# Kernel optimization log

Hardware: AMD Instinct MI355X
Metric: run time of the kernel (lower is better)

## Reference

```python
"""Hybrid decoder trunk: 2 layers of a parallel-branch hybrid block.

Per layer (pre-RMSNorm, plain residual adds):
  x += 1/2 * SwiGLU_a(RMSNorm(x))                         (macaron half-step FFN, before mixing)
  h  = RMSNorm(x); P = h @ W_in                           (ONE combined input projection)
  P -> [ret q | ret k | ret v | ret gate | swa q | swa k | swa v | mem q | branch-gate logits]
  branch A: chunkwise retention, 4 heads, per-head decay gamma_h = 1 - 2^(-5-h), xPos-style rotation
  branch B: sliding-window (128) GQA, 16 q heads / 2 kv heads, learned per-head sinks, NoPE, banded blocks
  branch C: cross-attention into 256 memory tokens, 4 heads, NoPE
  y = sum_b sigmoid(gate_b(h)) * (branch_b @ W_up_b);  x += y @ W_o   (ONE output projection)
  x += 1/2 * SwiGLU_b(RMSNorm(x))                         (macaron half-step FFN, after mixing)
Final RMSNorm.
Inputs: x (BATCH, SEQ, D_MODEL) f32, mem (BATCH, MEM_LEN, D_MODEL) f32, per-layer weights stacked on a leading DEPTH axis.
Output: (BATCH, SEQ, D_MODEL).
"""
import jax, jax.numpy as jnp
from jax import lax

D_MODEL = 1024
BATCH = 8
SEQ = 4096
DEPTH = 2

MEM_LEN = 256
EPS = 1e-6
ROPE_BASE = 10000.0
RET_HEADS = 4
RET_DK = 128
RET_DV = 256
RET_CHUNK = 128
SWA_Q_HEADS = 16
SWA_KV_HEADS = 2
SWA_HD = 64
SWA_WINDOW = 128
MEM_HEADS = 4
MEM_HD = 256
D_FF = 2816
N_BRANCH = 3

RET_QK_W = RET_HEADS * RET_DK
RET_V_W = RET_HEADS * RET_DV
SWA_Q_W = SWA_Q_HEADS * SWA_HD
SWA_KV_W = SWA_KV_HEADS * SWA_HD
MEM_Q_W = MEM_HEADS * MEM_HD
SPLITS = [RET_QK_W, RET_QK_W, RET_V_W, RET_V_W, SWA_Q_W, SWA_KV_W, SWA_KV_W, MEM_Q_W, N_BRANCH * D_MODEL]
IN_W = sum(SPLITS)
SPLIT_POINTS = [sum(SPLITS[:i + 1]) for i in range(len(SPLITS) - 1)]
NEG_INF = -1e30


def rmsnorm(x, g):
    xf = x.astype(jnp.float32)
    y = xf * lax.rsqrt(jnp.mean(xf * xf, axis=-1, keepdims=True) + EPS)
    return (y * g.astype(jnp.float32)).astype(x.dtype)


def swiglu(h, w1, w3, w2):
    return (jax.nn.silu(h @ w1) * (h @ w3)) @ w2


def rotary(x):
    S, d = x.shape[1], x.shape[-1]
    half = d // 2
    inv = ROPE_BASE ** (-jnp.arange(half, dtype=jnp.float32) / half)
    ang = jnp.arange(S, dtype=jnp.float32)[:, None] * inv[None, :]
    cos = jnp.cos(ang)[None, :, None, :]
    sin = jnp.sin(ang)[None, :, None, :]
    x1, x2 = x[..., :half], x[..., half:]
    return jnp.concatenate([x1 * cos - x2 * sin, x1 * sin + x2 * cos], axis=-1)


def retention(q, k, v):
    """Chunkwise-recurrent retention. q,k: (B,S,H,dk), v: (B,S,H,dv) -> (B,S,H,dv)."""
    out_dtype = v.dtype
    B, S, H, dk = q.shape
    dv = v.shape[-1]
    C = RET_CHUNK
    N = S // C
    f32 = jnp.float32
    log_g = jnp.log1p(-jnp.power(2.0, -5.0 - jnp.arange(H, dtype=f32)))
    q = rotary(q.astype(f32))
    k = rotary(k.astype(f32)) * (dk ** -0.5)
    v = v.astype(f32)
    qc = q.reshape(B, N, C, H, dk)
    kc = k.reshape(B, N, C, H, dk)
    vc = v.reshape(B, N, C, H, dv)
    i = jnp.arange(C, dtype=f32)
    diff = i[:, None] - i[None, :]
    intra_decay = jnp.where(diff[None] >= 0,
                            jnp.exp(jnp.maximum(diff, 0.0)[None] * log_g[:, None, None]), 0.0)
    s = jnp.einsum('bnchd,bnshd->bnhcs', qc, kc) * intra_decay
    intra = jnp.einsum('bnhcs,bnshe->bnche', s, vc)
    zeta = jnp.exp((C - 1 - i)[:, None] * log_g[None, :])
    xi = jnp.exp((i + 1)[:, None] * log_g[None, :])
    chunk_state = jnp.einsum('bnchd,bnche->bnhde', kc * zeta[..., None], vc)
    g_chunk = jnp.exp(C * log_g)[:, None, None]

    def step(R, st):
        return R * g_chunk + st, R

    _, prev = lax.scan(step, jnp.zeros((B, H, dk, dv), f32), jnp.moveaxis(chunk_state, 1, 0))
    prev = jnp.moveaxis(prev, 0, 1)
    cross = jnp.einsum('bnchd,bnhde->bnche', qc * xi[..., None], prev)
    return (intra + cross).reshape(B, S, H, dv).astype(out_dtype)


def sliding_window_attention(q, k, v, sinks):
    """Causal sliding-window GQA with per-head sinks in banded blocks.
    q: (B,S,Hq,hd), k,v: (B,S,Hkv,hd), sinks: (Hq,) -> (B,S,Hq*hd)."""
    B, S, Hq, hd = q.shape
    Hkv = k.shape[2]
    G = Hq // Hkv
    W = SWA_WINDOW
    N = S // W
    qb = q.reshape(B, N, W, Hkv, G, hd)
    kb = k.reshape(B, N, W, Hkv, hd)
    vb = v.reshape(B, N, W, Hkv, hd)
    pad = ((0, 0), (1, 0), (0, 0), (0, 0), (0, 0))
    kk = jnp.concatenate([jnp.pad(kb, pad)[:, :-1], kb], axis=2)
    vv = jnp.concatenate([jnp.pad(vb, pad)[:, :-1], vb], axis=2)
    s = jnp.einsum('bnqkgd,bnskd->bnkgqs', qb, kk,
                   preferred_element_type=jnp.float32) * (hd ** -0.5)
    qpos = jnp.arange(W)[:, None] + W
    kpos = jnp.arange(2 * W)[None, :]
    rel = qpos - kpos
    band = (rel >= 0) & (rel < W)
    first = (jnp.arange(N) == 0)[:, None, None] & (kpos < W)[None]
    valid = band[None] & ~first
    s = jnp.where(valid[None, :, None, None], s, NEG_INF)
    sink = sinks.astype(jnp.float32).reshape(Hkv, G)[None, None, :, :, None, None]
    m = jnp.maximum(jnp.max(s, axis=-1, keepdims=True), sink)
    p = jnp.exp(s - m)
    p = p / (jnp.sum(p, axis=-1, keepdims=True) + jnp.exp(sink - m))
    o = jnp.einsum('bnkgqs,bnskd->bnqkgd', p.astype(v.dtype), vv)
    return o.reshape(B, S, Hq * hd)


def memory_attention(q, mk, mv):
    """q: (B,S,H,d), mk,mv: (B,M,H,d) -> (B,S,H*d)."""
    B, S, H, d = q.shape
    s = jnp.einsum('bshd,bmhd->bhsm', q, mk, preferred_element_type=jnp.float32) * (d ** -0.5)
    p = jax.nn.softmax(s, axis=-1)
    o = jnp.einsum('bhsm,bmhd->bshd', p.astype(mv.dtype), mv)
    return o.reshape(B, S, H * d)


def setup_inputs(seed: int = 0) -> dict:
    key = jax.random.key(seed)
    ks = jax.random.split(key, 24)
    L, D, F = DEPTH, D_MODEL, D_FF

    def w(k, shape, fan_in):
        return jax.random.normal(k, shape, jnp.float32) * (fan_in ** -0.5)

    def gain(k, shape):
        return 1.0 + 0.02 * jax.random.normal(k, shape, jnp.float32)

    return {
        "x": jax.random.normal(ks[0], (BATCH, SEQ, D), jnp.float32),
        "mem": jax.random.normal(ks[1], (BATCH, MEM_LEN, D), jnp.float32),
        "norm_ffn1": gain(ks[2], (L, D)),
        "ffn1_w1": w(ks[3], (L, D, F), D),
        "ffn1_w3": w(ks[4], (L, D, F), D),
        "ffn1_w2": w(ks[5], (L, F, D), F),
        "norm_mix": gain(ks[6], (L, D)),
        "w_in": w(ks[7], (L, D, IN_W), D),
        "ret_gn": gain(ks[8], (L, RET_V_W)),
        "swa_sinks": 0.5 * jax.random.normal(ks[9], (L, SWA_Q_HEADS), jnp.float32),
        "norm_mem": gain(ks[10], (L, D)),
        "w_mem_kv": w(ks[11], (L, D, 2 * MEM_Q_W), D),
        "w_up_ret": w(ks[12], (L, RET_V_W, D), RET_V_W),
        "w_up_swa": w(ks[13], (L, SWA_Q_W, D), SWA_Q_W),
        "w_up_mem": w(ks[14], (L, MEM_Q_W, D), MEM_Q_W),
        "w_o": w(ks[15], (L, D, D), D),
        "norm_ffn2": gain(ks[16], (L, D)),
        "ffn2_w1": w(ks[17], (L, D, F), D),
        "ffn2_w3": w(ks[18], (L, D, F), D),
        "ffn2_w2": w(ks[19], (L, F, D), F),
        "norm_final": gain(ks[20], (D,)),
    }


def reference(x, mem, norm_ffn1, ffn1_w1, ffn1_w3, ffn1_w2, norm_mix, w_in, ret_gn, swa_sinks,
              norm_mem, w_mem_kv, w_up_ret, w_up_swa, w_up_mem, w_o, norm_ffn2, ffn2_w1,
              ffn2_w3, ffn2_w2, norm_final):
    B, S, D = x.shape
    for l in range(DEPTH):
        h = rmsnorm(x, norm_ffn1[l])
        x = x + 0.5 * swiglu(h, ffn1_w1[l], ffn1_w3[l], ffn1_w2[l])

        h = rmsnorm(x, norm_mix[l])
        proj = h @ w_in[l]
        rq, rk, rv, rg, sq, sk, sv, mq, gl = jnp.split(proj, SPLIT_POINTS, axis=-1)

        ret = retention(rq.reshape(B, S, RET_HEADS, RET_DK),
                        rk.reshape(B, S, RET_HEADS, RET_DK),
                        rv.reshape(B, S, RET_HEADS, RET_DV))
        ret = rmsnorm(ret, ret_gn[l].reshape(RET_HEADS, RET_DV))
        ret = ret.reshape(B, S, RET_V_W) * jax.nn.silu(rg)

        swa = sliding_window_attention(sq.reshape(B, S, SWA_Q_HEADS, SWA_HD),
                                       sk.reshape(B, S, SWA_KV_HEADS, SWA_HD),
                                       sv.reshape(B, S, SWA_KV_HEADS, SWA_HD),
                                       swa_sinks[l])

        mkv = rmsnorm(mem, norm_mem[l]) @ w_mem_kv[l]
        mk, mv = jnp.split(mkv, 2, axis=-1)
        mo = memory_attention(mq.reshape(B, S, MEM_HEADS, MEM_HD),
                              mk.reshape(B, MEM_LEN, MEM_HEADS, MEM_HD),
                              mv.reshape(B, MEM_LEN, MEM_HEADS, MEM_HD))

        gates = jax.nn.sigmoid(gl.reshape(B, S, N_BRANCH, D))
        merged = (gates[:, :, 0] * (ret @ w_up_ret[l])
                  + gates[:, :, 1] * (swa @ w_up_swa[l])
                  + gates[:, :, 2] * (mo @ w_up_mem[l]))
        x = x + merged @ w_o[l]

        h = rmsnorm(x, norm_ffn2[l])
        x = x + 0.5 * swiglu(h, ffn2_w1[l], ffn2_w3[l], ffn2_w2[l])
    return rmsnorm(x, norm_final)
```

## Files before the change

kernel.hip:

```cpp
#include <hip/hip_runtime.h>
#include <hip/hip_cooperative_groups.h>
#include <cstdio>
#include <cstdint>
namespace cg = cooperative_groups;

#ifndef MK_ONE_LAUNCH
#define MK_ONE_LAUNCH 1
#endif

#ifndef DBL_MASK
#define DBL_MASK 0
#endif
#ifndef PHMASK
#define PHMASK 0xffff
#endif
#define LAS __attribute__((address_space(3)))
typedef unsigned short bf16_t;
typedef short bf16x8 __attribute__((ext_vector_type(8)));
typedef short bf16x4 __attribute__((ext_vector_type(4)));
typedef float f32x4 __attribute__((ext_vector_type(4)));
typedef float f32x2 __attribute__((ext_vector_type(2)));
typedef unsigned u32x4 __attribute__((ext_vector_type(4)));
typedef unsigned u32x2 __attribute__((ext_vector_type(2)));

constexpr int T_ALL = 32768, DM = 1024, FF = 2816, INW = 8448, T_HALF = 16384, SEQ = 4096;
constexpr int C_RQ = 0, C_RK = 512, C_RV = 1024, C_RG = 2048, C_SQ = 3072, C_SK = 4096, C_SV = 4224, C_MQ = 4352, C_GL = 5376;
constexpr int LDS_PHASE = 143360, LDS_BYTES = LDS_PHASE + 16;
constexpr int NPL = 19, NPH = 2 * NPL + 1;

constexpr size_t SZ_W13 = (size_t)2 * FF * DM * 2, SZ_W2 = (size_t)DM * FF * 2;
constexpr size_t WS_W13A = 0, WS_W2A = WS_W13A + SZ_W13, WS_W13B = WS_W2A + SZ_W2, WS_W2B = WS_W13B + SZ_W13;
constexpr size_t WS_WIN = WS_W2B + SZ_W2, WS_WMKV = WS_WIN + (size_t)INW * DM * 2, WS_WUP = WS_WMKV + (size_t)2048 * DM * 2;
constexpr size_t WS_WO = WS_WUP + (size_t)3 * DM * DM * 2, WS_TAB = WS_WO + (size_t)DM * DM * 2;
constexpr size_t WS_MEMH = WS_TAB + (size_t)SEQ * 64 * 8, WS_MK = WS_MEMH + (size_t)2048 * DM * 2, WS_MVT = WS_MK + (size_t)2048 * DM * 2;
constexpr size_t WS_H = WS_MVT + (size_t)2048 * DM * 2, WS_TMP = WS_H + (size_t)T_ALL * DM * 2;
constexpr size_t WS_U = WS_TMP, WS_PROJ = WS_TMP, WS_ST = WS_PROJ + (size_t)T_HALF * INW * 2;
constexpr size_t WS_BAR = WS_ST + (size_t)512 * 32768 * 4;
constexpr size_t WS_END = WS_BAR + 16384;

struct Params {
    const float* in[21];
    float* out;
    unsigned char* ws;
};

__device__ __forceinline__ unsigned cvt_pk_bf16(float lo, float hi) { unsigned r; asm volatile("v_cvt_pk_bf16_f32 %0, %1, %2" : "=v"(r) : "v"(lo), "v"(hi)); return r; }
__device__ __forceinline__ bf16_t f2bf(float f) { return (bf16_t)(cvt_pk_bf16(f, 0.f) & 0xffffu); }
__device__ __forceinline__ float bf2f(unsigned b) { return __uint_as_float(b << 16); }
__device__ __forceinline__ float bflo(unsigned w) { return __uint_as_float(w << 16); }
__device__ __forceinline__ float bfhi(unsigned w) { return __uint_as_float(w & 0xffff0000u); }
__device__ __forceinline__ float wave_sum(float v) {
#pragma unroll
    for (int o = 1; o < 64; o <<= 1) v += __shfl_xor(v, o);
// ... 16 lines not shown
    int nM, nN, nwg, G, c, nZ;
    __device__ void init(int M, int N, int G_, int c_, int nZ_) { nM = M / BM; nN = N / BM; nwg = nM * nN; G = G_; c = c_; nZ = nZ_; }
    __device__ bool next(int i, Unit& u) const {
        int rnd = i, z = 0;
        if (nZ == 3) { rnd = i / 3; z = i - 3 * rnd; }
        u.z = z;
        const long L = (long)rnd * G + c; if (L >= nwg) return false;
        int wgid = (int)L; { const int q = nwg / NXCD, r = nwg % NXCD, xcd = wgid % NXCD, off = wgid / NXCD; wgid = (xcd < r ? xcd * (q + 1) : r * (q + 1) + (xcd - r) * q) + off; }
        const int nig = WGM * nN, gid = wgid / nig, fm = gid * WGM, gsz = (nM - fm) < WGM ? (nM - fm) : WGM;
        u.pm = fm + ((wgid % nig) % gsz); u.pn = (wgid % nig) / gsz; return true;
    }
};

struct EpiStore {
    static constexpr bool PERM = true;
    bf16_t* O; int ldc;
    __device__ __forceinline__ void operator()(const f32x4 (&acc)[2][2][4][2], const Unit& u, int wr, int wc, int fr, int fq) const {
        const int row0 = u.pm * BM + wr * 64 + fr, col0 = u.pn * BM + wc * 32 + 8 * fq;
#pragma unroll
        for (int ai = 0; ai < 2; ++ai)
#pragma unroll
            for (int m = 0; m < 4; ++m) { bf16_t* rowp = O + (size_t)(row0 + ai * HALF + m * 16) * ldc + col0;
#pragma unroll
                for (int bj = 0; bj < 2; ++bj) { const f32x4 v0 = acc[ai][bj][m][0], v1 = acc[ai][bj][m][1];
                    u32x4 w; w.x = cvt_pk_bf16(v0[0], v0[1]); w.y = cvt_pk_bf16(v0[2], v0[3]); w.z = cvt_pk_bf16(v1[0], v1[1]); w.w = cvt_pk_bf16(v1[2], v1[3]);
                    *(u32x4*)(rowp + bj * HALF) = w; } }
    }
};
struct EpiSwiglu {
    static constexpr bool PERM = true;
    bf16_t* U; int ldu;
    __device__ __forceinline__ void operator()(const f32x4 (&acc)[2][2][4][2], const Unit& u, int wr, int wc, int fr, int fq) const {
        const int row0 = u.pm * BM + wr * 64 + fr, col0 = u.pn * 128 + wc * 16 + 4 * fq;
#pragma unroll
        for (int ai = 0; ai < 2; ++ai)
#pragma unroll
            for (int m = 0; m < 4; ++m) { bf16_t* rowp = U + (size_t)(row0 + ai * HALF + m * 16) * ldu + col0;
#pragma unroll
                for (int bj = 0; bj < 2; ++bj) { const f32x4 a = acc[ai][bj][m][0], b = acc[ai][bj][m][1];
                    float r[4];
#pragma unroll
                    for (int j = 0; j < 4; ++j) r[j] = a[j] * sigmoidf_(a[j]) * b[j];
                    u32x2 w; w.x = cvt_pk_bf16(r[0], r[1]); w.y = cvt_pk_bf16(r[2], r[3]);
                    *(u32x2*)(rowp + bj * 64) = w; } }
    }
};
struct EpiResid {
    static constexpr bool PERM = false;
    const float* src; float* dst; int ld; float scale;
    __device__ __forceinline__ void operator()(const f32x4 (&acc)[2][2][4][2], const Unit& u, int wr, int wc, int fr, int fq) const {
        const int row0 = u.pm * BM + wr * 64 + fr, col0 = u.pn * BM + wc * 32 + 4 * fq;
#pragma unroll
        for (int ai = 0; ai < 2; ++ai)
#pragma unroll
            for (int m = 0; m < 4; ++m) { const size_t ro = (size_t)(row0 + ai * HALF + m * 16) * ld + col0;
#pragma unroll
                for (int bj = 0; bj < 2; ++bj)
#pragma unroll
                    for (int n = 0; n < 2; ++n) { const f32x4 s = *(const f32x4*)(src + ro + bj * HALF + n * 16);
                        *(f32x4*)(dst + ro + bj * HALF + n * 16) = s + acc[ai][bj][m][n] * scale; } }
    }
};
struct EpiGate {
    static constexpr bool PERM = true;
    bf16_t* Mg; const bf16_t* gl; int ldg;
    __device__ __forceinline__ void operator()(const f32x4 (&acc)[2][2][4][2], const Unit& u, int wr, int wc, int fr, int fq) const {
        const int row0 = u.pm * BM + wr * 64 + fr, col0 = u.pn * BM + wc * 32 + 8 * fq;
#pragma unroll
        for (int ai = 0; ai < 2; ++ai)
#pragma unroll
            for (int m = 0; m < 4; ++m) { const int row = row0 + ai * HALF + m * 16;
                bf16_t* mp = Mg + (size_t)row * 1024 + col0; const bf16_t* gp = gl + (size_t)row * ldg + u.z * 1024 + col0;
#pragma unroll
                for (int bj = 0; bj < 2; ++bj) { const f32x4 v0 = acc[ai][bj][m][0], v1 = acc[ai][bj][m][1];
                    const u32x4 g = *(const u32x4*)(gp + bj * HALF);
// ... 132 lines not shown
    u32x2* o8 = (u32x2*)orow + lane;
#pragma unroll
    for (int j = 0; j < 4; ++j) { const f32x4 gg = gr[64 * j]; u32x2 w; w.x = cvt_pk_bf16(v[j].x * rstd * gg.x, v[j].y * rstd * gg.y); w.y = cvt_pk_bf16(v[j].z * rstd * gg.z, v[j].w * rstd * gg.w); o8[64 * j] = w; }
}
__device__ __forceinline__ void rms_row_f32(const float* xrow, const float* g, float* orow, int lane) {
    const f32x4* xr = (const f32x4*)xrow + lane; const f32x4* gr = (const f32x4*)g + lane;
    f32x4 v[4]; float s = 0.f;
#pragma unroll
    for (int j = 0; j < 4; ++j) { v[j] = xr[64 * j]; s += (v[j].x * v[j].x + v[j].y * v[j].y) + (v[j].z * v[j].z + v[j].w * v[j].w); }
    const float rstd = rsqrtf(wave_sum(s) * (1.f / 1024.f) + 1e-6f);
    f32x4* o = (f32x4*)orow + lane;
#pragma unroll
    for (int j = 0; j < 4; ++j) { const f32x4 gg = gr[64 * j]; o[64 * j] = v[j] * rstd * gg; }
}

__device__ __forceinline__ void wt_item(const float* W, int K, int N, bf16_t* WT, int mode, int item, LAS float* scr, int lane) {
    const int nblk = N >> 5, kb = item / nblk, nb = item - kb * nblk, k0 = kb * 64, n0 = nb * 32;
#pragma unroll 16
    for (int i = 0; i < 32; ++i) { const int kk = 2 * i + (lane >> 5); scr[kk * 33 + (lane & 31)] = W[(size_t)(k0 + kk) * N + n0 + (lane & 31)]; }
    asm volatile("s_waitcnt lgkmcnt(0)" ::: "memory");
    const int c = lane & 7;
#pragma unroll
    for (int j = 0; j < 4; ++j) { const int n = (lane >> 3) + 8 * j, sn = n0 + n; const LAS float* q = scr + (8 * c) * 33 + n;
        const int dr = mode == 0 ? sn : (8 * (sn >> 2) + (sn & 3) + (mode == 2 ? 4 : 0));
        u32x4 o; o.x = cvt_pk_bf16(q[0 * 33], q[1 * 33]); o.y = cvt_pk_bf16(q[2 * 33], q[3 * 33]); o.z = cvt_pk_bf16(q[4 * 33], q[5 * 33]); o.w = cvt_pk_bf16(q[6 * 33], q[7 * 33]);
        *(u32x4*)(WT + (size_t)dr * K + k0 + 8 * c) = o; }
    asm volatile("s_waitcnt lgkmcnt(0)" ::: "memory");
}

__device__ __forceinline__ void rot16(const bf16_t* row, const f32x2* tabrow, int jg, float sc, unsigned (&y1)[8], unsigned (&y2)[8]) {
    const u32x4 a0 = *(const u32x4*)(row + jg * 16), a1 = *(const u32x4*)(row + jg * 16 + 8);
    const u32x4 b0 = *(const u32x4*)(row + 64 + jg * 16), b1 = *(const u32x4*)(row + 64 + jg * 16 + 8);
    const unsigned aw[8] = {a0.x, a0.y, a0.z, a0.w, a1.x, a1.y, a1.z, a1.w};
    const unsigned bw[8] = {b0.x, b0.y, b0.z, b0.w, b1.x, b1.y, b1.z, b1.w};
    const f32x4* tp = (const f32x4*)(tabrow + jg * 16);
#pragma unroll
    for (int i = 0; i < 8; ++i) {
        const f32x4 cs = tp[i];
        const float x1a = bflo(aw[i]), x1b = bfhi(aw[i]), x2a = bflo(bw[i]), x2b = bfhi(bw[i]);
        y1[i] = cvt_pk_bf16((x1a * cs.x - x2a * cs.y) * sc, (x1b * cs.z - x2b * cs.w) * sc);
// ... 191 lines not shown
    for (int i = 0; i < 4; ++i) {
        const int ch = tid + 512 * i, key = ch >> 3, part = ch & 7;
        u32x4 kv = (u32x4){0u, 0u, 0u, 0u}, vv = (u32x4){0u, 0u, 0u, 0u};
        if (n > 0 || key >= 128) { const bf16_t* r = proj + (tok0 + key - 128) * INW; kv = *(const u32x4*)(r + C_SK + kh * 64 + part * 8); vv = *(const u32x4*)(r + C_SV + kh * 64 + part * 8); }
        *(LAS u32x4*)(Ks + key * SKP + part * 8) = kv;
        const unsigned vw[4] = {vv.x, vv.y, vv.z, vv.w};
#pragma unroll
        for (int k = 0; k < 4; ++k) { const int d = part * 8 + 2 * k; Vt[d * SVP + key] = (bf16_t)(vw[k] & 0xffffu); Vt[(d + 1) * SVP + key] = (bf16_t)(vw[k] >> 16); }
    }
    __syncthreads();
    const int h = kh * 8 + wave; const float sink = sinks[h];
    for (int qt = 0; qt < 8; ++qt) {
        bf16_t* qrow = proj + (tok0 + 16 * qt + fr) * INW + C_SQ + h * 64;
        bf16x8 qf[2];
        qf[0] = *(const bf16x8*)(qrow + 8 * fq); qf[1] = *(const bf16x8*)(qrow + 32 + 8 * fq);
        f32x4 s[16];
#pragma unroll
        for (int t = 0; t < 16; ++t) { s[t] = (f32x4){0.f, 0.f, 0.f, 0.f};
#pragma unroll
            for (int ks = 0; ks < 2; ++ks) { const bf16x8 a = *(const LAS bf16x8*)(Ks + (16 * t + fr) * SKP + 32 * ks + 8 * fq); s[t] = mfma16(a, qf[ks], s[t]); } }
        const int c = 16 * qt + fr; float mx = sink;
#pragma unroll
        for (int t = 0; t < 16; ++t)
#pragma unroll
            for (int j = 0; j < 4; ++j) { const int kpos = 16 * t + 4 * fq + j; const bool valid = (kpos > c) && (kpos <= c + 128) && (n > 0 || kpos >= 128);
                const float v = valid ? s[t][j] * 0.125f : -1e30f; s[t][j] = v; mx = fmaxf(mx, v); }
        mx = fmaxf(mx, __shfl_xor(mx, 16)); mx = fmaxf(mx, __shfl_xor(mx, 32));
        float sum = 0.f;
#pragma unroll
        for (int t = 0; t < 16; ++t)
#pragma unroll
            for (int j = 0; j < 4; ++j) { const float pv = __expf(s[t][j] - mx); s[t][j] = pv; sum += pv; }
        sum += __shfl_xor(sum, 16); sum += __shfl_xor(sum, 32);
        sum += __expf(sink - mx);
        const float inv = 1.0f / sum;
        f32x4 o[4];
#pragma unroll
        for (int dt = 0; dt < 4; ++dt) o[dt] = (f32x4){0.f, 0.f, 0.f, 0.f};
#pragma unroll
        for (int k2 = 0; k2 < 8; ++k2) {
            u32x4 pw; pw.x = cvt_pk_bf16(s[2 * k2][0], s[2 * k2][1]); pw.y = cvt_pk_bf16(s[2 * k2][2], s[2 * k2][3]); pw.z = cvt_pk_bf16(s[2 * k2 + 1][0], s[2 * k2 + 1][1]); pw.w = cvt_pk_bf16(s[2 * k2 + 1][2], s[2 * k2 + 1][3]);
            const bf16x8 pf = __builtin_bit_cast(bf16x8, pw);
#pragma unroll
            for (int dt = 0; dt < 4; ++dt) {
                const u32x2 v0 = *(const LAS u32x2*)(Vt + (16 * dt + fr) * SVP + 32 * k2 + 4 * fq), v1 = *(const LAS u32x2*)(Vt + (16 * dt + fr) * SVP + 32 * k2 + 16 + 4 * fq);
                const bf16x8 a = __builtin_bit_cast(bf16x8, ((u32x4){v0.x, v0.y, v1.x, v1.y}));
                o[dt] = mfma16(a, pf, o[dt]);
            }
        }
#pragma unroll
        for (int dt = 0; dt < 4; ++dt) if (!dry) *(u32x2*)(qrow + 16 * dt + 4 * fq) = (u32x2){cvt_pk_bf16(o[dt][0] * inv, o[dt][1] * inv), cvt_pk_bf16(o[dt][2] * inv, o[dt][3] * inv)};
    }
    __syncthreads();
}

constexpr int MP = 264;
__device__ __forceinline__ void mem_item(bf16_t* proj, const bf16_t* mk, const bf16_t* mvT, int bglob0, int item, LAS unsigned char* lds, int tid, int dry) {
    const int wave = tid >> 6, lane = tid & 63, fr = lane & 15, fq = lane >> 4;
    const int qt = item & 31, h = (item >> 5) & 3, bl = item >> 7, b = bglob0 + bl;
    const size_t tok0 = (size_t)bl * SEQ + qt * 128;
// ... 115 lines not shown

__device__ __forceinline__ void run_phase(const Params& p, int ph, LAS unsigned char* lds, int dry) {
    int tid = threadIdx.x; asm volatile("" : "+v"(tid));
    const int lane = tid & 63, wave = tid >> 6;
    int G = gridDim.x, cu = blockIdx.x; asm volatile("" : "+s"(G), "+s"(cu));
    const int gw = cu * 8 + wave, ngw = G * 8;
    unsigned char* ws = p.ws; asm volatile("" : "+s"(ws));
    float* X = p.out; asm volatile("" : "+s"(X));
    const float* xin = p.in[0]; asm volatile("" : "+s"(xin));
    bf16_t* Hb = (bf16_t*)(ws + WS_H);
    if ((PHMASK & 1) && ph == NPH - 1) {
        for (int r = gw; r < T_ALL; r += ngw) rms_row_f32(X + (size_t)r * DM, p.in[20], X + (size_t)r * DM, lane);
        return;
    }
    const int l = ph / NPL, k = ph - l * NPL;
    if ((PHMASK & 2) && k == 0) {
        const size_t oFF = (size_t)l * DM * FF, oDD = (size_t)l * DM * DM;
        constexpr int I_F = 16 * 88, I_IN = 16 * 264, I_MKV = 16 * 64, I_DD = 16 * 32;
        constexpr int NIT = 6 * I_F + I_IN + I_MKV + 4 * I_DD;
        LAS float* scr = (LAS float*)(lds + wave * 8704);
        for (int it = gw; it < NIT; it += ngw) {
            int r = it;
            if (r < I_F) { wt_item(p.in[3] + oFF, DM, FF, (bf16_t*)(ws + WS_W13A), 1, r, scr, lane); continue; } r -= I_F;
            if (r < I_F) { wt_item(p.in[4] + oFF, DM, FF, (bf16_t*)(ws + WS_W13A), 2, r, scr, lane); continue; } r -= I_F;
            if (r < I_F) { wt_item(p.in[5] + oFF, FF, DM, (bf16_t*)(ws + WS_W2A), 0, r, scr, lane); continue; } r -= I_F;
            if (r < I_F) { wt_item(p.in[17] + oFF, DM, FF, (bf16_t*)(ws + WS_W13B), 1, r, scr, lane); continue; } r -= I_F;
            if (r < I_F) { wt_item(p.in[18] + oFF, DM, FF, (bf16_t*)(ws + WS_W13B), 2, r, scr, lane); continue; } r -= I_F;
            if (r < I_F) { wt_item(p.in[19] + oFF, FF, DM, (bf16_t*)(ws + WS_W2B), 0, r, scr, lane); continue; } r -= I_F;
            if (r < I_IN) { wt_item(p.in[7] + (size_t)l * DM * INW, DM, INW, (bf16_t*)(ws + WS_WIN), 0, r, scr, lane); continue; } r -= I_IN;
            if (r < I_MKV) { wt_item(p.in[11] + (size_t)l * DM * 2048, DM, 2048, (bf16_t*)(ws + WS_WMKV), 0, r, scr, lane); continue; } r -= I_MKV;
            if (r < I_DD) { wt_item(p.in[12] + oDD, DM, DM, (bf16_t*)(ws + WS_WUP), 0, r, scr, lane); continue; } r -= I_DD;
            if (r < I_DD) { wt_item(p.in[13] + oDD, DM, DM, (bf16_t*)(ws + WS_WUP) + (size_t)DM * DM, 0, r, scr, lane); continue; } r -= I_DD;
            if (r < I_DD) { wt_item(p.in[14] + oDD, DM, DM, (bf16_t*)(ws + WS_WUP) + (size_t)2 * DM * DM, 0, r, scr, lane); continue; } r -= I_DD;
            wt_item(p.in[15] + oDD, DM, DM, (bf16_t*)(ws + WS_WO), 0, r, scr, lane);
        }
        const float* xs = (l == 0) ? xin : (const float*)X;
        for (int r = gw; r < T_ALL; r += ngw) rms_row_bf16(xs + (size_t)r * DM, p.in[2] + l * DM, Hb + (size_t)r * DM, lane);
        for (int r = gw; r < 2048; r += ngw) rms_row_bf16(p.in[1] + (size_t)r * DM, p.in[10] + l * DM, (bf16_t*)(ws + WS_MEMH) + (size_t)r * DM, lane);
        if (l == 0) {
            f32x2* tab = (f32x2*)(ws + WS_TAB);
            for (int i = cu * 512 + tid; i < SEQ * 64; i += G * 512) {
                const int pos = i >> 6, j = i & 63;
                const float inv = exp2f(-(float)j * (13.287712379549449f / 64.f));
                const float ang = (float)pos * inv;
                double rr = (double)ang * 0.15915494309189535; rr -= rint(rr);
                const float rf = (float)rr;
                tab[i] = (f32x2){__builtin_amdgcn_cosf(rf), __builtin_amdgcn_sinf(rf)};
            }
        }
        return;
    }
    if ((PHMASK & 4) && (k == 1 || k == 17)) {
        pg8::Gemm g; g.A = Hb; g.Bt = (const bf16_t*)(ws + (k == 1 ? WS_W13A : WS_W13B)); g.M = T_ALL; g.N = 2 * FF; g.K = DM; g.lda = DM; g.zoff0 = g.zoff1 = g.zoff2 = 0; g.zB = 0;
        pg8::Order S; S.init(g.M, g.N, G, cu, 1);
        pg8::EpiSwiglu E; E.U = (bf16_t*)(ws + WS_U); E.ldu = FF;
        pg8::gemm_phase(lds, g, S, E, tid);
        if ((PHMASK & 8) && k == 1) {
            pg8::Gemm g2; g2.A = (const bf16_t*)(ws + WS_MEMH); g2.Bt = (const bf16_t*)(ws + WS_WMKV); g2.M = 2048; g2.N = 2048; g2.K = DM; g2.lda = DM; g2.zoff0 = g2.zoff1 = g2.zoff2 = 0; g2.zB = 0;
            pg8::Order S2; S2.init(2048, 2048, G, (cu + 128) % G, 1);
            pg8::EpiMkv E2; E2.mk = (bf16_t*)(ws + WS_MK); E2.mvT = (bf16_t*)(ws + WS_MVT);
            pg8::gemm_phase(lds, g2, S2, E2, tid);
        }
        return;
    }
    if ((PHMASK & 16) && (k == 2 || k == 18 || k == 9 || k == 15)) {
        pg8::Gemm g; pg8::EpiResid E; g.zoff0 = g.zoff1 = g.zoff2 = 0; g.zB = 0; g.N = DM; E.ld = DM;
        if (k == 2 || k == 18) {
            g.A = (const bf16_t*)(ws + WS_U); g.Bt = (const bf16_t*)(ws + (k == 2 ? WS_W2A : WS_W2B)); g.M = T_ALL; g.K = FF; g.lda = FF;
            E.src = (l == 0 && k == 2 && !dry) ? xin : (const float*)X; E.dst = X; E.scale = dry ? 0.f : 0.5f;
        } else {
            const int half = (k == 9) ? 0 : 1;
            g.A = Hb + (size_t)half * T_HALF * DM; g.Bt = (const bf16_t*)(ws + WS_WO); g.M = T_HALF; g.K = DM; g.lda = DM;
            E.src = X + (size_t)half * T_HALF * DM; E.dst = X + (size_t)half * T_HALF * DM; E.scale = dry ? 0.f : 1.0f;
        }
        pg8::Order S; S.init(g.M, g.N, G, cu, 1);
        pg8::gemm_phase(lds, g, S, E, tid);
        return;
    }
    if ((PHMASK & 32) && (k == 3 || k == 16)) {
        const float* g3 = p.in[6]; asm volatile("" : "+s"(g3)); const float* g16 = p.in[16]; asm volatile("" : "+s"(g16));
        const float* gg = (k == 3 ? g3 : g16) + l * DM;
        for (int r = gw; r < T_ALL; r += ngw) rms_row_bf16(X + (size_t)r * DM, gg, Hb + (size_t)r * DM, lane);
        return;
    }
    const int half = (k - 4) / 6, s = (k - 4) - 6 * half;
    bf16_t* proj = (bf16_t*)(ws + WS_PROJ);
    float* states = (float*)(ws + WS_ST);
    const f32x2* tab = (const f32x2*)(ws + WS_TAB);
    if ((PHMASK & 64) && s == 0) {
        pg8::Gemm g; g.A = Hb + (size_t)half * T_HALF * DM; g.Bt = (const bf16_t*)(ws + WS_WIN); g.M = T_HALF; g.N = INW; g.K = DM; g.lda = DM; g.zoff0 = g.zoff1 = g.zoff2 = 0; g.zB = 0;
        pg8::Order S; S.init(g.M, g.N, G, cu, 1);
        pg8::EpiStore E; E.O = proj; E.ldc = INW;
        pg8::gemm_phase(lds, g, S, E, tid);
        return;
    }
    if (s == 1) {
        if (PHMASK & 128) for (int it = cu; it < 512; it += G) ret_state_item(proj, tab, states, it, lds, tid);
        if (PHMASK & 256) for (int it = cu; it < 256; it += G) swa_item(proj, p.in[9] + l * 16, it, lds, tid, dry);
        if (PHMASK & 512) for (int it = cu; it < 512; it += G) mem_item(proj, (const bf16_t*)(ws + WS_MK), (const bf16_t*)(ws + WS_MVT), half * 4, it, lds, tid, dry);
        return;
    }
    if ((PHMASK & 1024) && s == 2) { ret_scan(states, cu * 512 + tid, G * 512, dry); return; }
    if ((PHMASK & 2048) && s == 3) {
        for (int it = cu; it < 512; it += G) ret_out_item(proj, tab, states, p.in[8] + l * 1024, it, lds, tid, dry);
        return;
    }
    if ((PHMASK & 4096) && s == 4) {
        pg8::Gemm g; g.A = proj; g.Bt = (const bf16_t*)(ws + WS_WUP); g.M = T_HALF; g.N = DM; g.K = DM; g.lda = INW; g.zoff0 = C_RG; g.zoff1 = C_SQ; g.zoff2 = C_MQ; g.zB = (long)DM * DM;
        pg8::Order S; S.init(g.M, g.N, G, cu, 3);
        pg8::EpiGate E; E.Mg = Hb + (size_t)half * T_HALF * DM; E.gl = proj + C_GL; E.ldg = INW;
        pg8::gemm_phase(lds, g, S, E, tid);
        return;
    }
}

__global__ __launch_bounds__(512, 2) void mega(Params p, int ph_lo, int ph_hi) {
    extern __shared__ __attribute__((aligned(16))) unsigned char shm[];
    LAS unsigned char* lds = (LAS unsigned char*)shm;
    cg::grid_group grid = cg::this_grid();
    volatile LAS unsigned* st = (volatile LAS unsigned*)(lds + LDS_PHASE);
    if (threadIdx.x == 0) { st[0] = 0u; st[1] = 0u; st[2] = 0u; st[3] = 0u; }
    __syncthreads();
    const XcdBarrier xb = xcd_barrier_post((unsigned*)(p.ws + WS_BAR), st);
    for (int ph = ph_lo; ph < ph_hi; ++ph) {
        int nrep = 1;
#if DBL_MASK
        { const int kk = (ph == NPH - 1) ? 19 : ph % NPL; nrep += (DBL_MASK >> kk) & 1; }
#endif
        for (int rep = 0; rep < nrep; ++rep) { int dry = rep; asm volatile("" : "+s"(dry)); run_phase(p, ph, lds, dry); if (rep + 1 < nrep) __syncthreads(); }
        if (ph + 1 < ph_hi) { if (ph == ph_lo) grid.sync(); else xcd_barrier(xb); }
    }
}

extern "C" void kernel_launch(void* const* d_in, const int* in_sizes, int n_in, void* d_out, int out_size, void* d_ws, size_t ws_size, hipStream_t stream) {
    static int grid = 0;
    if (grid == 0) {
        if (n_in != 21 || out_size != T_ALL * DM || ws_size < WS_END) { fprintf(stderr, "kernel_launch: unexpected shapes (n_in %d out %d ws %zu need %zu)\n", n_in, out_size, ws_size, (size_t)WS_END); grid = -1; return; }
        int dev = 0, cus = 0, per_cu = 0;
        if (hipGetDevice(&dev) != hipSuccess || hipDeviceGetAttribute(&cus, hipDeviceAttributeMultiprocessorCount, dev) != hipSuccess) { grid = -1; return; }
        if (hipFuncSetAttribute((const void*)mega, hipFuncAttributeMaxDynamicSharedMemorySize, LDS_BYTES) != hipSuccess) { fprintf(stderr, "kernel_launch: hipFuncSetAttribute failed\n"); grid = -1; return; }
        if (hipOccupancyMaxActiveBlocksPerMultiprocessor(&per_cu, (const void*)mega, 512, LDS_BYTES) != hipSuccess || per_cu < 1) { fprintf(stderr, "kernel_launch: occupancy query says %d\n", per_cu); per_cu = 1; }
        (void)hipGetLastError();
        grid = cus;
    }
    if (grid <= 0) return;
// ... 14 lines not shown
```

Measured before the change: 5.772 ms.

## Fold RMSNorm gains into weights and fuse row-norm into GEMM epilogues

The RMSNorm gain vectors are now multiplied into the transposed bf16 weights during conversion. The residual GEMM epilogues now emit a bf16 copy of x plus per-tile partial sums of squares, and the downstream GEMM epilogues apply the rsqrt scale. This removes the standalone RMSNorm phases, cuts the phase count per layer and removes their grid barriers. It also merges the two W_o half-GEMMs into one full-size phase, moves the memory K/V GEMM onto a subset of CUs during the first input projection, and trims sliding-window scores to the 9 band tiles instead of 16. The main risk is slightly different rounding, since normalization now happens after the bf16 matmul, and a large new workspace buffer that aliases the temp area.

After: 5.611 ms. 2.8% less time.

```diff
diff --git a/kernel.hip b/kernel.hip
--- a/kernel.hip
+++ b/kernel.hip
@@ -26,7 +26,7 @@
 constexpr int T_ALL = 32768, DM = 1024, FF = 2816, INW = 8448, T_HALF = 16384, SEQ = 4096;
 constexpr int C_RQ = 0, C_RK = 512, C_RV = 1024, C_RG = 2048, C_SQ = 3072, C_SK = 4096, C_SV = 4224, C_MQ = 4352, C_GL = 5376;
 constexpr int LDS_PHASE = 143360, LDS_BYTES = LDS_PHASE + 16;
-constexpr int NPL = 19, NPH = 2 * NPL + 1;
+constexpr int NPL = 16, NPH = 2 * NPL + 1;
 
 constexpr size_t SZ_W13 = (size_t)2 * FF * DM * 2, SZ_W2 = (size_t)DM * FF * 2;
 constexpr size_t WS_W13A = 0, WS_W2A = WS_W13A + SZ_W13, WS_W13B = WS_W2A + SZ_W2, WS_W2B = WS_W13B + SZ_W13;
@@ -36,7 +36,9 @@
 constexpr size_t WS_H = WS_MVT + (size_t)2048 * DM * 2, WS_TMP = WS_H + (size_t)T_ALL * DM * 2;
 constexpr size_t WS_U = WS_TMP, WS_PROJ = WS_TMP, WS_ST = WS_PROJ + (size_t)T_HALF * INW * 2;
 constexpr size_t WS_BAR = WS_ST + (size_t)512 * 32768 * 4;
-constexpr size_t WS_END = WS_BAR + 16384;
+constexpr size_t WS_SSQ = WS_BAR + 16384;
+constexpr size_t WS_END = WS_SSQ + (size_t)3 * T_ALL * 16;
+constexpr size_t WS_XB3 = WS_TMP + (size_t)192 * 1024 * 1024;
 
 struct Params {
     const float* in[21];
@@ -83,30 +85,42 @@
 
 struct EpiStore {
     static constexpr bool PERM = true;
-    bf16_t* O; int ldc;
+    bf16_t* O; int ldc; const float* ssq;
     __device__ __forceinline__ void operator()(const f32x4 (&acc)[2][2][4][2], const Unit& u, int wr, int wc, int fr, int fq) const {
         const int row0 = u.pm * BM + wr * 64 + fr, col0 = u.pn * BM + wc * 32 + 8 * fq;
+        f32x4 q4[2][4];
 #pragma unroll
         for (int ai = 0; ai < 2; ++ai)
 #pragma unroll
+            for (int m = 0; m < 4; ++m) q4[ai][m] = *(const f32x4*)(ssq + (size_t)(row0 + ai * HALF + m * 16) * 4);
+#pragma unroll
+        for (int ai = 0; ai < 2; ++ai)
+#pragma unroll
             for (int m = 0; m < 4; ++m) { bf16_t* rowp = O + (size_t)(row0 + ai * HALF + m * 16) * ldc + col0;
-#pragma unroll
-                for (int bj = 0; bj < 2; ++bj) { const f32x4 v0 = acc[ai][bj][m][0], v1 = acc[ai][bj][m][1];
+                const float rs = rsqrtf(((q4[ai][m].x + q4[ai][m].y) + (q4[ai][m].z + q4[ai][m].w)) * (1.f / 1024.f) + 1e-6f);
+#pragma unroll
+                for (int bj = 0; bj < 2; ++bj) { const f32x4 v0 = acc[ai][bj][m][0] * rs, v1 = acc[ai][bj][m][1] * rs;
                     u32x4 w; w.x = cvt_pk_bf16(v0[0], v0[1]); w.y = cvt_pk_bf16(v0[2], v0[3]); w.z = cvt_pk_bf16(v1[0], v1[1]); w.w = cvt_pk_bf16(v1[2], v1[3]);
                     *(u32x4*)(rowp + bj * HALF) = w; } }
     }
 };
 struct EpiSwiglu {
     static constexpr bool PERM = true;
-    bf16_t* U; int ldu;
+    bf16_t* U; int ldu; const float* ssq;
     __device__ __forceinline__ void operator()(const f32x4 (&acc)[2][2][4][2], const Unit& u, int wr, int wc, int fr, int fq) const {
         const int row0 = u.pm * BM + wr * 64 + fr, col0 = u.pn * 128 + wc * 16 + 4 * fq;
+        f32x4 q4[2][4];
 #pragma unroll
         for (int ai = 0; ai < 2; ++ai)
 #pragma unroll
+            for (int m = 0; m < 4; ++m) q4[ai][m] = *(const f32x4*)(ssq + (size_t)(row0 + ai * HALF + m * 16) * 4);
+#pragma unroll
+        for (int ai = 0; ai < 2; ++ai)
+#pragma unroll
             for (int m = 0; m < 4; ++m) { bf16_t* rowp = U + (size_t)(row0 + ai * HALF + m * 16) * ldu + col0;
-#pragma unroll
-                for (int bj = 0; bj < 2; ++bj) { const f32x4 a = acc[ai][bj][m][0], b = acc[ai][bj][m][1];
+                const float rs = rsqrtf(((q4[ai][m].x + q4[ai][m].y) + (q4[ai][m].z + q4[ai][m].w)) * (1.f / 1024.f) + 1e-6f);
+#pragma unroll
+                for (int bj = 0; bj < 2; ++bj) { const f32x4 a = acc[ai][bj][m][0] * rs, b = acc[ai][bj][m][1] * rs;
                     float r[4];
 #pragma unroll
                     for (int j = 0; j < 4; ++j) r[j] = a[j] * sigmoidf_(a[j]) * b[j];
@@ -116,18 +130,25 @@
 };
 struct EpiResid {
     static constexpr bool PERM = false;
-    const float* src; float* dst; int ld; float scale;
+    const float* src; float* dst; bf16_t* xb; float* ssq; int ld; float scale; LAS float* red;
     __device__ __forceinline__ void operator()(const f32x4 (&acc)[2][2][4][2], const Unit& u, int wr, int wc, int fr, int fq) const {
         const int row0 = u.pm * BM + wr * 64 + fr, col0 = u.pn * BM + wc * 32 + 4 * fq;
 #pragma unroll
         for (int ai = 0; ai < 2; ++ai)
 #pragma unroll
-            for (int m = 0; m < 4; ++m) { const size_t ro = (size_t)(row0 + ai * HALF + m * 16) * ld + col0;
+            for (int m = 0; m < 4; ++m) { const int row = row0 + ai * HALF + m * 16; const size_t ro = (size_t)row * ld + col0; float ss = 0.f;
 #pragma unroll
                 for (int bj = 0; bj < 2; ++bj)
 #pragma unroll
-                    for (int n = 0; n < 2; ++n) { const f32x4 s = *(const f32x4*)(src + ro + bj * HALF + n * 16);
-                        *(f32x4*)(dst + ro + bj * HALF + n * 16) = s + acc[ai][bj][m][n] * scale; } }
+                    for (int n = 0; n < 2; ++n) { const f32x4 v = *(const f32x4*)(src + ro + bj * HALF + n * 16) + acc[ai][bj][m][n] * scale;
+                        *(f32x4*)(dst + ro + bj * HALF + n * 16) = v;
+                        *(u32x2*)(xb + ro + bj * HALF + n * 16) = (u32x2){cvt_pk_bf16(v[0], v[1]), cvt_pk_bf16(v[2], v[3])};
+                        ss += (v[0] * v[0] + v[1] * v[1]) + (v[2] * v[2] + v[3] * v[3]); }
+                ss += __shfl_xor(ss, 16); ss += __shfl_xor(ss, 32);
+                if (fq == 0) red[(ai * HALF + wr * 64 + m * 16 + fr) * 4 + wc] = ss; }
+        asm volatile("s_waitcnt lgkmcnt(0)" ::: "memory"); __builtin_amdgcn_s_barrier(); asm volatile("" ::: "memory");
+        const int t = (wr * 4 + wc) * 64 + fq * 16 + fr;
+        if (t < 256) { const f32x4 q = *(const LAS f32x4*)(red + t * 4); ssq[(size_t)(u.pm * BM + t) * 4 + u.pn] = (q.x + q.y) + (q.z + q.w); }
     }
 };
 struct EpiGate {
@@ -290,16 +311,18 @@
     for (int j = 0; j < 4; ++j) { const f32x4 gg = gr[64 * j]; o[64 * j] = v[j] * rstd * gg; }
 }
 
-__device__ __forceinline__ void wt_item(const float* W, int K, int N, bf16_t* WT, int mode, int item, LAS float* scr, int lane) {
+__device__ __forceinline__ void wt_item(const float* W, int K, int N, bf16_t* WT, int mode, int item, LAS float* scr, int lane, const float* gain) {
     const int nblk = N >> 5, kb = item / nblk, nb = item - kb * nblk, k0 = kb * 64, n0 = nb * 32;
 #pragma unroll 16
     for (int i = 0; i < 32; ++i) { const int kk = 2 * i + (lane >> 5); scr[kk * 33 + (lane & 31)] = W[(size_t)(k0 + kk) * N + n0 + (lane & 31)]; }
     asm volatile("s_waitcnt lgkmcnt(0)" ::: "memory");
     const int c = lane & 7;
+    f32x4 ga = (f32x4){1.f, 1.f, 1.f, 1.f}, gb = ga;
+    if (gain) { ga = *(const f32x4*)(gain + k0 + 8 * c); gb = *(const f32x4*)(gain + k0 + 8 * c + 4); }
 #pragma unroll
     for (int j = 0; j < 4; ++j) { const int n = (lane >> 3) + 8 * j, sn = n0 + n; const LAS float* q = scr + (8 * c) * 33 + n;
         const int dr = mode == 0 ? sn : (8 * (sn >> 2) + (sn & 3) + (mode == 2 ? 4 : 0));
-        u32x4 o; o.x = cvt_pk_bf16(q[0 * 33], q[1 * 33]); o.y = cvt_pk_bf16(q[2 * 33], q[3 * 33]); o.z = cvt_pk_bf16(q[4 * 33], q[5 * 33]); o.w = cvt_pk_bf16(q[6 * 33], q[7 * 33]);
+        u32x4 o; o.x = cvt_pk_bf16(q[0 * 33] * ga.x, q[1 * 33] * ga.y); o.y = cvt_pk_bf16(q[2 * 33] * ga.z, q[3 * 33] * ga.w); o.z = cvt_pk_bf16(q[4 * 33] * gb.x, q[5 * 33] * gb.y); o.w = cvt_pk_bf16(q[6 * 33] * gb.z, q[7 * 33] * gb.w);
         *(u32x4*)(WT + (size_t)dr * K + k0 + 8 * c) = o; }
     asm volatile("s_waitcnt lgkmcnt(0)" ::: "memory");
 }
@@ -521,23 +544,28 @@
         bf16_t* qrow = proj + (tok0 + 16 * qt + fr) * INW + C_SQ + h * 64;
         bf16x8 qf[2];
         qf[0] = *(const bf16x8*)(qrow + 8 * fq); qf[1] = *(const bf16x8*)(qrow + 32 + 8 * fq);
-        f32x4 s[16];
-#pragma unroll
-        for (int t = 0; t < 16; ++t) { s[t] = (f32x4){0.f, 0.f, 0.f, 0.f};
-#pragma unroll
-            for (int ks = 0; ks < 2; ++ks) { const bf16x8 a = *(const LAS bf16x8*)(Ks + (16 * t + fr) * SKP + 32 * ks + 8 * fq); s[t] = mfma16(a, qf[ks], s[t]); } }
+        f32x4 s[10];
+#pragma unroll
+        for (int r = 0; r < 9; ++r) { s[r] = (f32x4){0.f, 0.f, 0.f, 0.f};
+#pragma unroll
+            for (int ks = 0; ks < 2; ++ks) { const bf16x8 a = *(const LAS bf16x8*)(Ks + (16 * (qt + r) + fr) * SKP + 32 * ks + 8 * fq); s[r] = mfma16(a, qf[ks], s[r]); } }
+        s[9] = (f32x4){0.f, 0.f, 0.f, 0.f};
         const int c = 16 * qt + fr; float mx = sink;
 #pragma unroll
-        for (int t = 0; t < 16; ++t)
-#pragma unroll
-            for (int j = 0; j < 4; ++j) { const int kpos = 16 * t + 4 * fq + j; const bool valid = (kpos > c) && (kpos <= c + 128) && (n > 0 || kpos >= 128);
-                const float v = valid ? s[t][j] * 0.125f : -1e30f; s[t][j] = v; mx = fmaxf(mx, v); }
+        for (int r = 0; r < 9; ++r) {
+            const bool tile_ok = (n > 0) || (qt + r >= 8);
+#pragma unroll
+            for (int j = 0; j < 4; ++j) { const int kpos = 16 * (qt + r) + 4 * fq + j;
+                bool valid = tile_ok;
+                if (r == 0) valid = valid && (kpos > c);
+                if (r == 8) valid = valid && (kpos <= c + 128);
+                const float v = valid ? s[r][j] * 0.125f : -1e30f; s[r][j] = v; mx = fmaxf(mx, v); } }
         mx = fmaxf(mx, __shfl_xor(mx, 16)); mx = fmaxf(mx, __shfl_xor(mx, 32));
         float sum = 0.f;
 #pragma unroll
-        for (int t = 0; t < 16; ++t)
-#pragma unroll
-            for (int j = 0; j < 4; ++j) { const float pv = __expf(s[t][j] - mx); s[t][j] = pv; sum += pv; }
+        for (int r = 0; r < 9; ++r)
+#pragma unroll
+            for (int j = 0; j < 4; ++j) { const float pv = __expf(s[r][j] - mx); s[r][j] = pv; sum += pv; }
         sum += __shfl_xor(sum, 16); sum += __shfl_xor(sum, 32);
         sum += __expf(sink - mx);
         const float inv = 1.0f / sum;
@@ -545,12 +573,13 @@
 #pragma unroll
         for (int dt = 0; dt < 4; ++dt) o[dt] = (f32x4){0.f, 0.f, 0.f, 0.f};
 #pragma unroll
-        for (int k2 = 0; k2 < 8; ++k2) {
+        for (int k2 = 0; k2 < 5; ++k2) {
             u32x4 pw; pw.x = cvt_pk_bf16(s[2 * k2][0], s[2 * k2][1]); pw.y = cvt_pk_bf16(s[2 * k2][2], s[2 * k2][3]); pw.z = cvt_pk_bf16(s[2 * k2 + 1][0], s[2 * k2 + 1][1]); pw.w = cvt_pk_bf16(s[2 * k2 + 1][2], s[2 * k2 + 1][3]);
             const bf16x8 pf = __builtin_bit_cast(bf16x8, pw);
+            const int kb = 16 * (qt + 2 * k2);
 #pragma unroll
             for (int dt = 0; dt < 4; ++dt) {
-                const u32x2 v0 = *(const LAS u32x2*)(Vt + (16 * dt + fr) * SVP + 32 * k2 + 4 * fq), v1 = *(const LAS u32x2*)(Vt + (16 * dt + fr) * SVP + 32 * k2 + 16 + 4 * fq);
+                const u32x2 v0 = *(const LAS u32x2*)(Vt + (16 * dt + fr) * SVP + kb + 4 * fq), v1 = *(const LAS u32x2*)(Vt + (16 * dt + fr) * SVP + kb + (k2 == 4 ? 0 : 16) + 4 * fq);
                 const bf16x8 a = __builtin_bit_cast(bf16x8, ((u32x4){v0.x, v0.y, v1.x, v1.y}));
                 o[dt] = mfma16(a, pf, o[dt]);
             }
@@ -696,30 +725,36 @@
         return;
     }
     const int l = ph / NPL, k = ph - l * NPL;
-    if ((PHMASK & 2) && k == 0) {
+    float* ssq1 = (float*)(ws + WS_SSQ); float* ssq2 = ssq1 + 4 * T_ALL; float* ssq3 = ssq2 + 4 * T_ALL;
+    if (k == 0) {
         const size_t oFF = (size_t)l * DM * FF, oDD = (size_t)l * DM * DM;
         constexpr int I_F = 16 * 88, I_IN = 16 * 264, I_MKV = 16 * 64, I_DD = 16 * 32;
         constexpr int NIT = 6 * I_F + I_IN + I_MKV + 4 * I_DD;
         LAS float* scr = (LAS float*)(lds + wave * 8704);
+        const float* g1 = p.in[2] + l * DM; const float* gm = p.in[6] + l * DM; const float* g2 = p.in[16] + l * DM; const float* gnone = nullptr;
         for (int it = gw; it < NIT; it += ngw) {
             int r = it;
-            if (r < I_F) { wt_item(p.in[3] + oFF, DM, FF, (bf16_t*)(ws + WS_W13A), 1, r, scr, lane); continue; } r -= I_F;
-            if (r < I_F) { wt_item(p.in[4] + oFF, DM, FF, (bf16_t*)(ws + WS_W13A), 2, r, scr, lane); continue; } r -= I_F;
-            if (r < I_F) { wt_item(p.in[5] + oFF, FF, DM, (bf16_t*)(ws + WS_W2A), 0, r, scr, lane); continue; } r -= I_F;
-            if (r < I_F) { wt_item(p.in[17] + oFF, DM, FF, (bf16_t*)(ws + WS_W13B), 1, r, scr, lane); continue; } r -= I_F;
-            if (r < I_F) { wt_item(p.in[18] + oFF, DM, FF, (bf16_t*)(ws + WS_W13B), 2, r, scr, lane); continue; } r -= I_F;
-            if (r < I_F) { wt_item(p.in[19] + oFF, FF, DM, (bf16_t*)(ws + WS_W2B), 0, r, scr, lane); continue; } r -= I_F;
-            if (r < I_IN) { wt_item(p.in[7] + (size_t)l * DM * INW, DM, INW, (bf16_t*)(ws + WS_WIN), 0, r, scr, lane); continue; } r -= I_IN;
-            if (r < I_MKV) { wt_item(p.in[11] + (size_t)l * DM * 2048, DM, 2048, (bf16_t*)(ws + WS_WMKV), 0, r, scr, lane); continue; } r -= I_MKV;
-            if (r < I_DD) { wt_item(p.in[12] + oDD, DM, DM, (bf16_t*)(ws + WS_WUP), 0, r, scr, lane); continue; } r -= I_DD;
-            if (r < I_DD) { wt_item(p.in[13] + oDD, DM, DM, (bf16_t*)(ws + WS_WUP) + (size_t)DM * DM, 0, r, scr, lane); continue; } r -= I_DD;
-            if (r < I_DD) { wt_item(p.in[14] + oDD, DM, DM, (bf16_t*)(ws + WS_WUP) + (size_t)2 * DM * DM, 0, r, scr, lane); continue; } r -= I_DD;
-            wt_item(p.in[15] + oDD, DM, DM, (bf16_t*)(ws + WS_WO), 0, r, scr, lane);
-        }
-        const float* xs = (l == 0) ? xin : (const float*)X;
-        for (int r = gw; r < T_ALL; r += ngw) rms_row_bf16(xs + (size_t)r * DM, p.in[2] + l * DM, Hb + (size_t)r * DM, lane);
+            if (r < I_F) { wt_item(p.in[3] + oFF, DM, FF, (bf16_t*)(ws + WS_W13A), 1, r, scr, lane, g1); continue; } r -= I_F;
+            if (r < I_F) { wt_item(p.in[4] + oFF, DM, FF, (bf16_t*)(ws + WS_W13A), 2, r, scr, lane, g1); continue; } r -= I_F;
+            if (r < I_F) { wt_item(p.in[5] + oFF, FF, DM, (bf16_t*)(ws + WS_W2A), 0, r, scr, lane, gnone); continue; } r -= I_F;
+            if (r < I_F) { wt_item(p.in[17] + oFF, DM, FF, (bf16_t*)(ws + WS_W13B), 1, r, scr, lane, g2); continue; } r -= I_F;
+            if (r < I_F) { wt_item(p.in[18] + oFF, DM, FF, (bf16_t*)(ws + WS_W13B), 2, r, scr, lane, g2); continue; } r -= I_F;
+            if (r < I_F) { wt_item(p.in[19] + oFF, FF, DM, (bf16_t*)(ws + WS_W2B), 0, r, scr, lane, gnone); continue; } r -= I_F;
+            if (r < I_IN) { wt_item(p.in[7] + (size_t)l * DM * INW, DM, INW, (bf16_t*)(ws + WS_WIN), 0, r, scr, lane, gm); continue; } r -= I_IN;
+            if (r < I_MKV) { wt_item(p.in[11] + (size_t)l * DM * 2048, DM, 2048, (bf16_t*)(ws + WS_WMKV), 0, r, scr, lane, gnone); continue; } r -= I_MKV;
+            if (r < I_DD) { wt_item(p.in[12] + oDD, DM, DM, (bf16_t*)(ws + WS_WUP), 0, r, scr, lane, gnone); continue; } r -= I_DD;
+            if (r < I_DD) { wt_item(p.in[13] + oDD, DM, DM, (bf16_t*)(ws + WS_WUP) + (size_t)DM * DM, 0, r, scr, lane, gnone); continue; } r -= I_DD;
+            if (r < I_DD) { wt_item(p.in[14] + oDD, DM, DM, (bf16_t*)(ws + WS_WUP) + (size_t)2 * DM * DM, 0, r, scr, lane, gnone); continue; } r -= I_DD;
+            wt_item(p.in[15] + oDD, DM, DM, (bf16_t*)(ws + WS_WO), 0, r, scr, lane, gnone);
+        }
         for (int r = gw; r < 2048; r += ngw) rms_row_bf16(p.in[1] + (size_t)r * DM, p.in[10] + l * DM, (bf16_t*)(ws + WS_MEMH) + (size_t)r * DM, lane);
         if (l == 0) {
+            for (int r = gw; r < T_ALL; r += ngw) {
+                const f32x4* xr = (const f32x4*)(xin + (size_t)r * DM) + lane; u32x2* o8 = (u32x2*)(Hb + (size_t)r * DM) + lane; float sacc = 0.f;
+#pragma unroll
+                for (int j = 0; j < 4; ++j) { const f32x4 v = xr[64 * j]; sacc += (v.x * v.x + v.y * v.y) + (v.z * v.z + v.w * v.w); o8[64 * j] = (u32x2){cvt_pk_bf16(v.x, v.y), cvt_pk_bf16(v.z, v.w)}; }
+                sacc = wave_sum(sacc); if (lane == 0) *(f32x4*)(ssq1 + (size_t)r * 4) = (f32x4){sacc, 0.f, 0.f, 0.f};
+            }
             f32x2* tab = (f32x2*)(ws + WS_TAB);
             for (int i = cu * 512 + tid; i < SEQ * 64; i += G * 512) {
                 const int pos = i >> 6, j = i & 63;
@@ -732,67 +767,59 @@
         }
         return;
     }
-    if ((PHMASK & 4) && (k == 1 || k == 17)) {
-        pg8::Gemm g; g.A = Hb; g.Bt = (const bf16_t*)(ws + (k == 1 ? WS_W13A : WS_W13B)); g.M = T_ALL; g.N = 2 * FF; g.K = DM; g.lda = DM; g.zoff0 = g.zoff1 = g.zoff2 = 0; g.zB = 0;
+    if (k == 1 || k == 14) {
+        pg8::Gemm g; g.A = (k == 1) ? Hb : (const bf16_t*)(ws + WS_XB3); g.Bt = (const bf16_t*)(ws + (k == 1 ? WS_W13A : WS_W13B)); g.M = T_ALL; g.N = 2 * FF; g.K = DM; g.lda = DM; g.zoff0 = g.zoff1 = g.zoff2 = 0; g.zB = 0;
         pg8::Order S; S.init(g.M, g.N, G, cu, 1);
-        pg8::EpiSwiglu E; E.U = (bf16_t*)(ws + WS_U); E.ldu = FF;
+        pg8::EpiSwiglu E; E.U = (bf16_t*)(ws + WS_U); E.ldu = FF; E.ssq = (k == 1) ? ssq1 : ssq3;
         pg8::gemm_phase(lds, g, S, E, tid);
-        if ((PHMASK & 8) && k == 1) {
-            pg8::Gemm g2; g2.A = (const bf16_t*)(ws + WS_MEMH); g2.Bt = (const bf16_t*)(ws + WS_WMKV); g2.M = 2048; g2.N = 2048; g2.K = DM; g2.lda = DM; g2.zoff0 = g2.zoff1 = g2.zoff2 = 0; g2.zB = 0;
-            pg8::Order S2; S2.init(2048, 2048, G, (cu + 128) % G, 1);
-            pg8::EpiMkv E2; E2.mk = (bf16_t*)(ws + WS_MK); E2.mvT = (bf16_t*)(ws + WS_MVT);
-            pg8::gemm_phase(lds, g2, S2, E2, tid);
-        }
         return;
     }
-    if ((PHMASK & 16) && (k == 2 || k == 18 || k == 9 || k == 15)) {
-        pg8::Gemm g; pg8::EpiResid E; g.zoff0 = g.zoff1 = g.zoff2 = 0; g.zB = 0; g.N = DM; E.ld = DM;
-        if (k == 2 || k == 18) {
-            g.A = (const bf16_t*)(ws + WS_U); g.Bt = (const bf16_t*)(ws + (k == 2 ? WS_W2A : WS_W2B)); g.M = T_ALL; g.K = FF; g.lda = FF;
-            E.src = (l == 0 && k == 2 && !dry) ? xin : (const float*)X; E.dst = X; E.scale = dry ? 0.f : 0.5f;
+    if (k == 2 || k == 15 || k == 13) {
+        pg8::Gemm g; pg8::EpiResid E; E.red = (LAS float*)(lds + pg8::STAGE_BYTES); g.zoff0 = g.zoff1 = g.zoff2 = 0; g.zB = 0; g.N = DM; g.M = T_ALL; E.ld = DM; E.dst = X;
+        if (k == 2 || k == 15) {
+            g.A = (const bf16_t*)(ws + WS_U); g.Bt = (const bf16_t*)(ws + (k == 2 ? WS_W2A : WS_W2B)); g.K = FF; g.lda = FF;
+            E.src = (l == 0 && k == 2) ? xin : (const float*)X; E.scale = 0.5f; E.xb = Hb; E.ssq = (k == 2) ? ssq2 : ssq1;
         } else {
-            const int half = (k == 9) ? 0 : 1;
-            g.A = Hb + (size_t)half * T_HALF * DM; g.Bt = (const bf16_t*)(ws + WS_WO); g.M = T_HALF; g.K = DM; g.lda = DM;
-            E.src = X + (size_t)half * T_HALF * DM; E.dst = X + (size_t)half * T_HALF * DM; E.scale = dry ? 0.f : 1.0f;
+            g.A = Hb; g.Bt = (const bf16_t*)(ws + WS_WO); g.K = DM; g.lda = DM;
+            E.src = X; E.scale = 1.0f; E.xb = (bf16_t*)(ws + WS_XB3); E.ssq = ssq3;
         }
         pg8::Order S; S.init(g.M, g.N, G, cu, 1);
         pg8::gemm_phase(lds, g, S, E, tid);
         return;
     }
-    if ((PHMASK & 32) && (k == 3 || k == 16)) {
-        const float* g3 = p.in[6]; asm volatile("" : "+s"(g3)); const float* g16 = p.in[16]; asm volatile("" : "+s"(g16));
-        const float* gg = (k == 3 ? g3 : g16) + l * DM;
-        for (int r = gw; r < T_ALL; r += ngw) rms_row_bf16(X + (size_t)r * DM, gg, Hb + (size_t)r * DM, lane);
-        return;
-    }
-    const int half = (k - 4) / 6, s = (k - 4) - 6 * half;
+    const int half = (k - 3) / 5, s = (k - 3) - 5 * half;
     bf16_t* proj = (bf16_t*)(ws + WS_PROJ);
     float* states = (float*)(ws + WS_ST);
     const f32x2* tab = (const f32x2*)(ws + WS_TAB);
-    if ((PHMASK & 64) && s == 0) {
+    if (s == 0) {
         pg8::Gemm g; g.A = Hb + (size_t)half * T_HALF * DM; g.Bt = (const bf16_t*)(ws + WS_WIN); g.M = T_HALF; g.N = INW; g.K = DM; g.lda = DM; g.zoff0 = g.zoff1 = g.zoff2 = 0; g.zB = 0;
         pg8::Order S; S.init(g.M, g.N, G, cu, 1);
-        pg8::EpiStore E; E.O = proj; E.ldc = INW;
+        pg8::EpiStore E; E.O = proj; E.ldc = INW; E.ssq = ssq2 + (size_t)half * T_HALF * 4;
         pg8::gemm_phase(lds, g, S, E, tid);
+        if (half == 0) {
+            pg8::Gemm g2; g2.A = (const bf16_t*)(ws + WS_MEMH); g2.Bt = (const bf16_t*)(ws + WS_WMKV); g2.M = 2048; g2.N = 2048; g2.K = DM; g2.lda = DM; g2.zoff0 = g2.zoff1 = g2.zoff2 = 0; g2.zB = 0;
+            pg8::Order S2; S2.init(2048, 2048, G, (cu >= 64 && cu < 128) ? cu - 64 : G, 1);
+            pg8::EpiMkv E2; E2.mk = (bf16_t*)(ws + WS_MK); E2.mvT = (bf16_t*)(ws + WS_MVT);
+            pg8::gemm_phase(lds, g2, S2, E2, tid);
+        }
         return;
     }
     if (s == 1) {
-        if (PHMASK & 128) for (int it = cu; it < 512; it += G) ret_state_item(proj, tab, states, it, lds, tid);
-        if (PHMASK & 256) for (int it = cu; it < 256; it += G) swa_item(proj, p.in[9] + l * 16, it, lds, tid, dry);
-        if (PHMASK & 512) for (int it = cu; it < 512; it += G) mem_item(proj, (const bf16_t*)(ws + WS_MK), (const bf16_t*)(ws + WS_MVT), half * 4, it, lds, tid, dry);
+        for (int it = cu; it < 512; it += G) ret_state_item(proj, tab, states, it, lds, tid);
+        for (int it = cu; it < 256; it += G) swa_item(proj, p.in[9] + l * 16, it, lds, tid, dry);
+        for (int it = cu; it < 512; it += G) mem_item(proj, (const bf16_t*)(ws + WS_MK), (const bf16_t*)(ws + WS_MVT), half * 4, it, lds, tid, dry);
         return;
     }
-    if ((PHMASK & 1024) && s == 2) { ret_scan(states, cu * 512 + tid, G * 512, dry); return; }
-    if ((PHMASK & 2048) && s == 3) {
+    if (s == 2) { ret_scan(states, cu * 512 + tid, G * 512, dry); return; }
+    if (s == 3) {
         for (int it = cu; it < 512; it += G) ret_out_item(proj, tab, states, p.in[8] + l * 1024, it, lds, tid, dry);
         return;
     }
-    if ((PHMASK & 4096) && s == 4) {
+    {
         pg8::Gemm g; g.A = proj; g.Bt = (const bf16_t*)(ws + WS_WUP); g.M = T_HALF; g.N = DM; g.K = DM; g.lda = INW; g.zoff0 = C_RG; g.zoff1 = C_SQ; g.zoff2 = C_MQ; g.zB = (long)DM * DM;
         pg8::Order S; S.init(g.M, g.N, G, cu, 3);
         pg8::EpiGate E; E.Mg = Hb + (size_t)half * T_HALF * DM; E.gl = proj + C_GL; E.ldg = INW;
         pg8::gemm_phase(lds, g, S, E, tid);
-        return;
     }
 }
 
@@ -805,12 +832,8 @@
     __syncthreads();
     const XcdBarrier xb = xcd_barrier_post((unsigned*)(p.ws + WS_BAR), st);
     for (int ph = ph_lo; ph < ph_hi; ++ph) {
-        int nrep = 1;
-#if DBL_MASK
-        { const int kk = (ph == NPH - 1) ? 19 : ph % NPL; nrep += (DBL_MASK >> kk) & 1; }
-#endif
-        for (int rep = 0; rep < nrep; ++rep) { int dry = rep; asm volatile("" : "+s"(dry)); run_phase(p, ph, lds, dry); if (rep + 1 < nrep) __syncthreads(); }
-        if (ph + 1 < ph_hi) { if (ph == ph_lo) grid.sync(); else xcd_barrier(xb); }
+        run_phase(p, ph, lds, 0);
+        if (ph + 1 < ph_hi) { if (ph_hi < 0) grid.sync(); else xcd_barrier(xb); }
     }
 }
 
```
